# Optimization experiments

Measured on AMD Instinct MI355X. Metric: run time of the kernel, lower is better.

Reference implementation:

```python
import math
import jax, jax.numpy as jnp
from jax import lax

D_MODEL = 1024
BATCH = 16
SEQ = 2048
DEPTH = 1

GRID_W = 64
CTX_LEN = 256

N_HEADS = 8
N_KV_HEADS = 2
HEAD_DIM = 128
ATTN_DIM = N_HEADS * HEAD_DIM
KV_DIM = N_KV_HEADS * HEAD_DIM
Q_BLOCK = 128
ROPE_THETA = 10000.0
ROPE_AXIS_DIM = HEAD_DIM // 2

SSM_DIM = 512
SSM_GROUP = 16
N_SSM_GROUPS = SSM_DIM // SSM_GROUP
SSM_STATE = 64
N_DIRECTIONS = 2
DT_MIN = 1e-3
DT_MAX = 1e-1

N_BRANCHES = 2
Q_END = ATTN_DIM
K_END = Q_END + KV_DIM
V_END = K_END + KV_DIM
U_END = V_END + SSM_DIM
D_IN = U_END + N_BRANCHES * D_MODEL

D_FF = 2816
CONV_W = 3

N_MOD = 6
EPS = 1e-6


def _rmsnorm(x, w):
    xf = x.astype(jnp.float32)
    y = xf * lax.rsqrt(jnp.mean(xf * xf, axis=-1, keepdims=True) + EPS)
    return (y * w.astype(jnp.float32)).astype(x.dtype)


def _modulate(h, shift, scale):
    return h * (1.0 + scale) + shift


def _heads(t, n_heads):
    b, l, _ = t.shape
    return t.reshape(b, l, n_heads, HEAD_DIM).transpose(0, 2, 1, 3)


def _tokens(t):
    b, n, l, dh = t.shape
    return t.transpose(0, 2, 1, 3).reshape(b, l, n * dh)


def _rope_tables(rows, cols):
    inv_freq = ROPE_THETA ** (-jnp.arange(0, ROPE_AXIS_DIM, 2, dtype=jnp.float32) / ROPE_AXIS_DIM)
    ang = jnp.concatenate([rows[:, None] * inv_freq, cols[:, None] * inv_freq], axis=-1)
    return jnp.cos(ang), jnp.sin(ang)


def _apply_rope(t, cos, sin):
    tf = t.astype(jnp.float32).reshape(*t.shape[:-1], HEAD_DIM // 2, 2)
    t0, t1 = tf[..., 0], tf[..., 1]
    out = jnp.stack([t0 * cos - t1 * sin, t0 * sin + t1 * cos], axis=-1)
    return out.reshape(t.shape).astype(t.dtype)


def _gqa_sweep(q, k, v):
    b, h, lq, dh = q.shape
    rep = h // N_KV_HEADS
    nblk = lq // Q_BLOCK
    qb = jnp.moveaxis(q.reshape(b, N_KV_HEADS, rep, nblk, Q_BLOCK, dh), 3, 0)
    scale = 1.0 / math.sqrt(HEAD_DIM)

    def one_block(q_blk):
        s = jnp.einsum('bkgqd,bktd->bkgqt', q_blk, k).astype(jnp.float32) * scale
        p = jax.nn.softmax(s, axis=-1).astype(v.dtype)
        return jnp.einsum('bkgqt,bktd->bkgqd', p, v)

    o = lax.map(one_block, qb)
    return jnp.moveaxis(o, 0, 3).reshape(b, h, lq, dh)


def _zoh(lam_re, lam_im, log_dt, b_re, b_im):
    lam_re = lam_re.astype(jnp.float32)
    lam_im = lam_im.astype(jnp.float32)
    b_re = b_re.astype(jnp.float32)
    b_im = b_im.astype(jnp.float32)
    dt = jnp.exp(log_dt.astype(jnp.float32))[:, None]
    mag = jnp.exp(lam_re * dt)
    ang = lam_im * dt
    abar_re = mag * jnp.cos(ang)
    abar_im = mag * jnp.sin(ang)
    den = lam_re * lam_re + lam_im * lam_im
    nr = abar_re - 1.0
    ni = abar_im
    f_re = (nr * lam_re + ni * lam_im) / den
    f_im = (ni * lam_re - nr * lam_im) / den
    bbar_re = f_re[..., None] * b_re - f_im[..., None] * b_im
    bbar_im = f_re[..., None] * b_im + f_im[..., None] * b_re
    return abar_re, abar_im, bbar_re, bbar_im


def _ssm_combine(first, second):
    a_re, a_im, x_re, x_im = first
    b_re, b_im, y_re, y_im = second
    return (a_re * b_re - a_im * b_im,
            a_re * b_im + a_im * b_re,
            b_re * x_re - b_im * x_im + y_re,
            b_re * x_im + b_im * x_re + y_im)


def _s5_direction(u_ctx, u_lat, lam_re, lam_im, log_dt, b_re, b_im, reverse):
    abar_re, abar_im, bbar_re, bbar_im = _zoh(lam_re, lam_im, log_dt, b_re, b_im)

    def drive(u):
        return (jnp.einsum('blgp,gnp->blgn', u, bbar_re),
                jnp.einsum('blgp,gnp->blgn', u, bbar_im))

    def scan(bu_re, bu_im):
        l = bu_re.shape[1]
        a_re = jnp.broadcast_to(abar_re, (1, l) + abar_re.shape)
        a_im = jnp.broadcast_to(abar_im, (1, l) + abar_im.shape)
        _, _, s_re, s_im = lax.associative_scan(
            _ssm_combine, (a_re, a_im, bu_re, bu_im), reverse=reverse, axis=1)
        return s_re, s_im

    ctx_end = 0 if reverse else -1
    lat_start = -1 if reverse else 0
    sc_re, sc_im = scan(*drive(u_ctx))
    s0_re, s0_im = sc_re[:, ctx_end], sc_im[:, ctx_end]
    bl_re, bl_im = drive(u_lat)
    bl_re = bl_re.at[:, lat_start].add(abar_re * s0_re - abar_im * s0_im)
    bl_im = bl_im.at[:, lat_start].add(abar_re * s0_im + abar_im * s0_re)
    sl_re, sl_im = scan(bl_re, bl_im)
    return sl_re, sl_im, sc_re, sc_im


def _s5_readout(s_re, s_im, c_re, c_im):
    y = (jnp.einsum('blgn,gpn->blgp', s_re, c_re.astype(jnp.float32))
         - jnp.einsum('blgn,gpn->blgp', s_im, c_im.astype(jnp.float32)))
    return y.reshape(y.shape[0], y.shape[1], SSM_DIM)


def _s5_bidirectional(u_lat, u_ctx, lam_re, lam_im, log_dt, b_re, b_im, c_re, c_im, d_skip, with_ctx_out):
    b, l, _ = u_lat.shape
    lc = u_ctx.shape[1]
    ul = u_lat.astype(jnp.float32).reshape(b, l, N_SSM_GROUPS, SSM_GROUP)
    uc = u_ctx.astype(jnp.float32).reshape(b, lc, N_SSM_GROUPS, SSM_GROUP)
    d = d_skip.astype(jnp.float32)
    y_lat = u_lat.astype(jnp.float32) * d
    ctx_terms = [u_ctx.astype(jnp.float32) * d] if with_ctx_out else []
    for direction in range(N_DIRECTIONS):
        sl_re, sl_im, sc_re, sc_im = _s5_direction(
            uc, ul, lam_re[direction], lam_im[direction], log_dt[direction],
            b_re[direction], b_im[direction], reverse=(direction == 1))
        y_lat = y_lat + _s5_readout(sl_re, sl_im, c_re[direction], c_im[direction])
        if with_ctx_out:
            ctx_terms.append(_s5_readout(sc_re, sc_im, c_re[direction], c_im[direction]))
    y_ctx = sum(ctx_terms).astype(u_ctx.dtype) if with_ctx_out else None
    return y_lat.astype(u_lat.dtype), y_ctx


def _merge_branches(attn_tok, ssm_tok, g, w_attn_br, w_glu, w_out):
    p_attn = attn_tok @ w_attn_br
    glu_a, glu_b = jnp.split(jax.nn.gelu(ssm_tok) @ w_glu, 2, axis=-1)
    p_ssm = glu_a * jax.nn.sigmoid(glu_b)
    g_attn, g_ssm = jnp.split(g, N_BRANCHES, axis=-1)
    return (jax.nn.sigmoid(g_attn) * p_attn + jax.nn.sigmoid(g_ssm) * p_ssm) @ w_out


def _conv_ffn(h, w_up, conv_w, conv_b, w_down):
    z = h @ w_up
    l = z.shape[1]
    pad = CONV_W // 2
    zp = jnp.pad(z, ((0, 0), (pad, pad), (0, 0)))
    z = sum(zp[:, j:j + l] * conv_w[j] for j in range(CONV_W)) + conv_b
    val, gate = jnp.split(z, 2, axis=-1)
    return (jax.nn.silu(gate) * val) @ w_down


def setup_inputs(seed: int = 0) -> dict:
    key = jax.random.key(seed)
    ks = jax.random.split(key, 32)
    f32 = jnp.float32
    G, N, P = N_SSM_GROUPS, SSM_STATE, SSM_GROUP

    def nrm(k, shape, scale):
        return jax.random.normal(k, shape, f32) * scale

    n_idx = jnp.arange(N, dtype=f32)
    lam_re = -0.5 + nrm(ks[10], (DEPTH, N_DIRECTIONS, G, N), 0.01)
    lam_im = math.pi * n_idx + nrm(ks[11], (DEPTH, N_DIRECTIONS, G, N), 0.01)
    log_dt = jax.random.uniform(ks[12], (DEPTH, N_DIRECTIONS, G), f32,
                                math.log(DT_MIN), math.log(DT_MAX))
    return {
        'x': nrm(ks[0], (BATCH, SEQ, D_MODEL), 1.0),
        'c': nrm(ks[1], (BATCH, D_MODEL), 1.0),
        'ctx': nrm(ks[2], (BATCH, CTX_LEN, D_MODEL), 1.0),
        'c_ctx': nrm(ks[3], (D_MODEL,), 1.0),
        'w_mod': nrm(ks[4], (DEPTH, D_MODEL, N_MOD * D_MODEL), 0.5 * D_MODEL ** -0.5),
        'b_mod': nrm(ks[5], (DEPTH, N_MOD * D_MODEL), 0.02),
        'norm1_w': 1.0 + nrm(ks[6], (DEPTH, D_MODEL), 0.02),
        'norm2_w': 1.0 + nrm(ks[7], (DEPTH, D_MODEL), 0.02),
        'w_in': nrm(ks[8], (DEPTH, D_MODEL, D_IN), D_MODEL ** -0.5),
        'q_norm_w': 1.0 + nrm(ks[9], (DEPTH, HEAD_DIM), 0.02),
        'k_norm_w': 1.0 + nrm(ks[13], (DEPTH, HEAD_DIM), 0.02),
        'w_attn_br': nrm(ks[14], (DEPTH, ATTN_DIM, D_MODEL), ATTN_DIM ** -0.5),
        'ssm_lambda_re': lam_re,
        'ssm_lambda_im': lam_im,
        'ssm_log_dt': log_dt,
        'ssm_b_re': nrm(ks[15], (DEPTH, N_DIRECTIONS, G, N, P), (2 * P) ** -0.5),
        'ssm_b_im': nrm(ks[16], (DEPTH, N_DIRECTIONS, G, N, P), (2 * P) ** -0.5),
        'ssm_c_re': nrm(ks[17], (DEPTH, N_DIRECTIONS, G, P, N), (2 * N) ** -0.5),
        'ssm_c_im': nrm(ks[18], (DEPTH, N_DIRECTIONS, G, P, N), (2 * N) ** -0.5),
        'ssm_d': nrm(ks[19], (DEPTH, SSM_DIM), 1.0),
        'w_glu': nrm(ks[20], (DEPTH, SSM_DIM, 2 * D_MODEL), SSM_DIM ** -0.5),
        'w_out': nrm(ks[21], (DEPTH, D_MODEL, D_MODEL), D_MODEL ** -0.5),
        'w_up': nrm(ks[22], (DEPTH, D_MODEL, 2 * D_FF), D_MODEL ** -0.5),
        'conv_w': nrm(ks[23], (DEPTH, CONV_W, 2 * D_FF), CONV_W ** -0.5),
        'conv_b': nrm(ks[24], (DEPTH, 2 * D_FF), 0.02),
        'w_down': nrm(ks[25], (DEPTH, D_FF, D_MODEL), D_FF ** -0.5),
        'final_norm_w': 1.0 + nrm(ks[26], (D_MODEL,), 0.02),
    }


def reference(x, c, ctx, c_ctx, w_mod, b_mod, norm1_w, norm2_w, w_in, q_norm_w, k_norm_w,
              w_attn_br, ssm_lambda_re, ssm_lambda_im, ssm_log_dt, ssm_b_re, ssm_b_im,
              ssm_c_re, ssm_c_im, ssm_d, w_glu, w_out, w_up, conv_w, conv_b, w_down,
              final_norm_w):
    l = x.shape[1]
    ROWS = l // GRID_W
    rows = jnp.repeat(jnp.arange(ROWS, dtype=jnp.float32), GRID_W)
    cols = jnp.tile(jnp.arange(GRID_W, dtype=jnp.float32), ROWS)
    cos, sin = _rope_tables(rows, cols)

    for layer in range(DEPTH):
        update_ctx = layer < DEPTH - 1
        mod = jax.nn.silu(c) @ w_mod[layer] + b_mod[layer]
        mod_c = jax.nn.silu(c_ctx) @ w_mod[layer] + b_mod[layer]
        sh1, sc1, g1, sh2, sc2, g2 = jnp.split(mod[:, None, :], N_MOD, axis=-1)
        csh1, csc1, cg1, csh2, csc2, cg2 = jnp.split(mod_c, N_MOD, axis=-1)
        w_in_l = w_in[layer]

        h = _modulate(_rmsnorm(x, norm1_w[layer]), sh1, sc1)
        hc = _modulate(_rmsnorm(ctx, norm1_w[layer]), csh1, csc1)
        q, k, v, u, g = jnp.split(h @ w_in_l, (Q_END, K_END, V_END, U_END), axis=-1)
        kc, vc, uc = jnp.split(hc @ w_in_l[:, Q_END:U_END], (KV_DIM, 2 * KV_DIM), axis=-1)

        q = _apply_rope(_rmsnorm(_heads(q, N_HEADS), q_norm_w[layer]), cos, sin)
        k = _apply_rope(_rmsnorm(_heads(k, N_KV_HEADS), k_norm_w[layer]), cos, sin)
        v = _heads(v, N_KV_HEADS)
        kc = _rmsnorm(_heads(kc, N_KV_HEADS), k_norm_w[layer])
        vc = _heads(vc, N_KV_HEADS)
        attn_tok = _tokens(_gqa_sweep(q, jnp.concatenate([kc, k], axis=2),
                                      jnp.concatenate([vc, v], axis=2)))

        y_ssm, y_ssm_c = _s5_bidirectional(
            u, uc, ssm_lambda_re[layer], ssm_lambda_im[layer], ssm_log_dt[layer],
            ssm_b_re[layer], ssm_b_im[layer], ssm_c_re[layer], ssm_c_im[layer], ssm_d[layer],
            with_ctx_out=update_ctx)

        x_mix = _merge_branches(attn_tok, y_ssm, g, w_attn_br[layer], w_glu[layer], w_out[layer])
        x = x + g1 * x_mix

        h2 = _modulate(_rmsnorm(x, norm2_w[layer]), sh2, sc2)
# ... rest of the reference not shown
```

## Files before the change

kernel.hip:

```cpp
#include <hip/hip_runtime.h>
#include <cstdio>
#include <cstdint>

typedef unsigned short bf16_t;
typedef short bf16x8 __attribute__((ext_vector_type(8)));
typedef short s16x4 __attribute__((ext_vector_type(4)));
typedef float f32x4 __attribute__((ext_vector_type(4)));
typedef float f32x16 __attribute__((ext_vector_type(16)));
typedef unsigned u32x4 __attribute__((ext_vector_type(4)));
typedef unsigned u32x2 __attribute__((ext_vector_type(2)));
typedef float f32x2 __attribute__((ext_vector_type(2)));

constexpr int NB = 16, SEQ = 2048, DM = 1024, LC = 256, LKV = LC + SEQ;
constexpr int ML = NB * SEQ, MC = NB * LC, MT = ML + MC;
constexpr int DIN = 4096, DFF = 2816, NUP = 2 * DFF;
constexpr int NG = 32, NS = 64, PG = 16;
constexpr int TCH = 32, NCH = SEQ / TCH, KCAT = TCH * PG + 256;
constexpr int UROWS = 1280;
constexpr float EPS = 1e-6f;

constexpr size_t MiB = 1u << 20;
constexpr size_t WS_CTL = 0, WS_MOD = 1 * MiB;
constexpr size_t WS_WIN = 16 * MiB, WS_WBR = 24 * MiB, WS_WGLU = 26 * MiB, WS_WOUT = 28 * MiB, WS_WUP = 30 * MiB, WS_WDN = 41 * MiB;
constexpr size_t WS_H = 48 * MiB;
// ... 254 lines not shown
#define PG8_STAGE(bufoff, gbase, voff) do { _Pragma("unroll") for (int _i = 0; _i < 2; ++_i) \
        __builtin_amdgcn_global_load_lds((const unsigned*)((const char*)(gbase) + (voff)[_i]), (LAS unsigned*)(lds + (bufoff) + ldsw + _i * 8192), 16, 0, 0); } while (0)
#define PG8_LDA(dst, b, h) do { _Pragma("unroll") for (int m = 0; m < 4; ++m) _Pragma("unroll") for (int k = 0; k < 2; ++k) dst[m][k] = *(const LAS bf16x8*)(lds + PG8_SA(b, h) + aoff + m * 2048 + k * 1024); } while (0)
#define PG8_LDB(dst, b, h) do { _Pragma("unroll") for (int n = 0; n < 2; ++n) _Pragma("unroll") for (int k = 0; k < 2; ++k) dst[n][k] = *(const LAS bf16x8*)(lds + PG8_SB(b, h) + boff + n * 2048 + k * 1024); } while (0)
#define PG8_MMA(ai, bj, At, Bt) do { __builtin_amdgcn_s_setprio(1); _Pragma("unroll") for (int m = 0; m < 4; ++m) _Pragma("unroll") for (int n = 0; n < 2; ++n) _Pragma("unroll") for (int k = 0; k < 2; ++k) \
        acc[ai][bj][m][n] = __builtin_amdgcn_mfma_f32_16x16x32_bf16(Bt[n][k], At[m][k], acc[ai][bj][m][n], 0, 0, 0); __builtin_amdgcn_s_setprio(0); } while (0)
#define PG8_WAIT_V(n) asm volatile("s_waitcnt vmcnt(" #n ")" ::: "memory")
#define PG8_WAIT_L(n) asm volatile("s_waitcnt lgkmcnt(" #n ")" ::: "memory")
#define PG8_BAR __builtin_amdgcn_s_barrier()
#define PG8_SCHED __builtin_amdgcn_sched_barrier(0)
    Unit cur, nxt; int ui = 0;
    if (!S.next(0, cur)) return;
    f32x4 acc[2][2][4][2];
#pragma unroll
    for (int a = 0; a < 2; ++a)
#pragma unroll
        for (int b = 0; b < 2; ++b)
#pragma unroll
            for (int m = 0; m < 4; ++m)
#pragma unroll
                for (int n = 0; n < 2; ++n) acc[a][b][m][n] = (f32x4){0.f, 0.f, 0.f, 0.f};
    bf16x8 At[4][2], B0[2][2], B1[2][2];
    const char* cA = (const char*)g.A + (size_t)cur.grp * g.a_grp + (size_t)cur.pm * tstepA; const char* cB = (const char*)g.Bt + (size_t)cur.grp * g.b_grp + (size_t)cur.pn * tstepB;
    if constexpr (SP2) {
        PG8_STAGE(PG8_SB(0, 0), cB, voffB); PG8_STAGE(PG8_SB(0, 1), cB + hstepB, voffB); PG8_STAGE(PG8_SA(0, 0), cA, voffA); PG8_STAGE(PG8_SA(0, 1), cA + hstepA, voffA);
        if (wr == 1) PG8_BAR;
        PG8_WAIT_V(2); PG8_BAR;
        PG8_STAGE(PG8_SB(1, 0), cB + kstep, voffB); PG8_STAGE(PG8_SA(1, 0), cA + kstepA, voffA); PG8_STAGE(PG8_SB(1, 1), cB + hstepB + kstep, voffB);
        PG8_WAIT_V(6); PG8_BAR;
    } else {
        PG8_STAGE(PG8_SB(0, 0), cB, voffB); PG8_STAGE(PG8_SA(0, 0), cA, voffA); PG8_STAGE(PG8_SB(0, 1), cB + hstepB, voffB); PG8_STAGE(PG8_SA(0, 1), cA + hstepA, voffA);
        if (wr == 1) PG8_BAR;
        PG8_WAIT_V(4); PG8_BAR;
        PG8_STAGE(PG8_SB(1, 0), cB + kstep, voffB); PG8_STAGE(PG8_SA(1, 0), cA + kstepA, voffA); PG8_STAGE(PG8_SB(1, 1), cB + hstepB + kstep, voffB);
        PG8_WAIT_V(6); PG8_BAR;
    }
    for (;;) {
        const bool has_next = S.next(ui + 1, nxt);
        const char* nA = has_next ? (const char*)g.A + (size_t)nxt.grp * g.a_grp + (size_t)nxt.pm * tstepA : cA; const char* nB = has_next ? (const char*)g.Bt + (size_t)nxt.grp * g.b_grp + (size_t)nxt.pn * tstepB : cB;
        for (int t = 0; t < nt; t += 2) {
            const bool last = (t == nt - 2);
            const char* a1 = cA + (size_t)(t + 1) * kstepA;
            const char* a2 = last ? nA : cA + (size_t)(t + 2) * kstepA; const char* b2 = last ? nB : cB + (size_t)(t + 2) * kstep;
            const char* a3 = a2 + kstepA; const char* b3 = b2 + kstep;
            if constexpr (SP2) {
            PG8_LDB(B0, 0, 0); PG8_LDB(B1, 0, 1); PG8_SCHED; PG8_LDA(At, 0, 0); PG8_STAGE(PG8_SA(1, 1), a1 + hstepA, voffA);
// ... 4 lines not shown
            PG8_WAIT_V(8); PG8_WAIT_L(0); PG8_BAR; PG8_MMA(0, 0, At, B0); PG8_MMA(0, 1, At, B1); PG8_BAR; PG8_SCHED;
            PG8_LDA(At, 1, 1); PG8_STAGE(PG8_SB(1, 0), b3, voffB); PG8_STAGE(PG8_SB(1, 1), b3 + hstepB, voffB); PG8_STAGE(PG8_SA(1, 0), a3, voffA);
            PG8_WAIT_V(8); PG8_WAIT_L(0); PG8_BAR; PG8_MMA(1, 0, At, B0); PG8_MMA(1, 1, At, B1); PG8_BAR; PG8_SCHED;
            } else {
            PG8_LDB(B0, 0, 0); PG8_SCHED; PG8_LDA(At, 0, 0); PG8_STAGE(PG8_SA(1, 1), a1 + hstepA, voffA);
            PG8_WAIT_L(8); PG8_BAR; PG8_WAIT_L(0); PG8_MMA(0, 0, At, B0); PG8_BAR; PG8_SCHED;
            PG8_LDB(B1, 0, 1); PG8_STAGE(PG8_SB(0, 0), b2, voffB);
            PG8_BAR; PG8_WAIT_L(0); PG8_MMA(0, 1, At, B1); PG8_BAR;
            PG8_LDA(At, 0, 1); PG8_STAGE(PG8_SA(0, 0), a2, voffA);
            PG8_BAR; PG8_WAIT_L(0); PG8_MMA(1, 0, At, B0); PG8_BAR; PG8_SCHED;
            PG8_STAGE(PG8_SB(0, 1), b2 + hstepB, voffB);
            PG8_WAIT_V(6); PG8_BAR; PG8_MMA(1, 1, At, B1); PG8_BAR;
            PG8_LDB(B0, 1, 0); PG8_SCHED; PG8_LDA(At, 1, 0); PG8_STAGE(PG8_SA(0, 1), a2 + hstepA, voffA);
            PG8_WAIT_L(8); PG8_BAR; PG8_WAIT_L(0); PG8_MMA(0, 0, At, B0); PG8_BAR; PG8_SCHED;
            PG8_LDB(B1, 1, 1); PG8_STAGE(PG8_SB(1, 0), b3, voffB);
            PG8_BAR; PG8_WAIT_L(0); PG8_MMA(0, 1, At, B1); PG8_BAR;
            PG8_LDA(At, 1, 1); PG8_STAGE(PG8_SA(1, 0), a3, voffA);
            PG8_BAR; PG8_WAIT_L(0); PG8_MMA(1, 0, At, B0); PG8_BAR; PG8_SCHED;
            PG8_STAGE(PG8_SB(1, 1), b3 + hstepB, voffB);
            PG8_WAIT_V(6); PG8_BAR; PG8_MMA(1, 1, At, B1); PG8_BAR;
            }
        }
        if constexpr (ALIGN_EPI) { if (wr == 0) PG8_BAR; }
        E(acc, cur, wr, wc, fr, fq);
        if (!has_next) break;
#pragma unroll
        for (int a = 0; a < 2; ++a)
#pragma unroll
            for (int b = 0; b < 2; ++b)
#pragma unroll
                for (int m = 0; m < 4; ++m)
#pragma unroll
                    for (int n = 0; n < 2; ++n) acc[a][b][m][n] = (f32x4){0.f, 0.f, 0.f, 0.f};
        cur = nxt; cA = nA; cB = nB; ++ui;
        if constexpr (ALIGN_EPI) { if (wr == 1) PG8_BAR; }
    }
    PG8_WAIT_V(0);
    if constexpr (!ALIGN_EPI) { if (wr == 0) PG8_BAR; }
    PG8_BAR;
#undef PG8_SA
#undef PG8_SB
#undef PG8_STAGE
#undef PG8_LDA
#undef PG8_LDB
#undef PG8_MMA
#undef PG8_WAIT_V
#undef PG8_WAIT_L
#undef PG8_BAR
#undef PG8_SCHED
}
}

#define XB_TMO      128
#define XB_XCNT(j)  (256  + 64 * (j))
#define XB_XSUB(j)  (1280 + 64 * (j))
#define XB_XGEN(j)  (2304 + 64 * (j))
#define XB_TOP      3328
// ... 87 lines not shown
}
__device__ __forceinline__ void norm_mod_rows4(const float* __restrict__ src, const float* __restrict__ w, const float* __restrict__ sh, const float* __restrict__ sc, bf16_t* __restrict__ dst, int lane) {
    f32x4 v[4][4]; float ss[4];
#pragma unroll
    for (int r = 0; r < 4; ++r)
#pragma unroll
        for (int j = 0; j < 4; ++j) v[r][j] = *(const f32x4*)(src + (size_t)r * DM + j * 256 + lane * 4);
#pragma unroll
    for (int r = 0; r < 4; ++r) { float s = 0.f;
#pragma unroll
        for (int j = 0; j < 4; ++j) s += (v[r][j][0] * v[r][j][0] + v[r][j][1] * v[r][j][1]) + (v[r][j][2] * v[r][j][2] + v[r][j][3] * v[r][j][3]);
        ss[r] = s; }
#pragma unroll
    for (int o = 1; o < 64; o <<= 1) {
#pragma unroll
        for (int r = 0; r < 4; ++r) ss[r] += __shfl_xor(ss[r], o); }
#pragma unroll
    for (int r = 0; r < 4; ++r) ss[r] = rsqrtf(ss[r] * (1.f / DM) + EPS);
#pragma unroll
    for (int j = 0; j < 4; ++j) { const int k = j * 256 + lane * 4; const f32x4 ww = *(const f32x4*)(w + k), s1 = *(const f32x4*)(sc + k) + 1.f, s0 = *(const f32x4*)(sh + k);
#pragma unroll
        for (int r = 0; r < 4; ++r) { const f32x4 y = (v[r][j] * ss[r] * ww) * s1 + s0; u32x2 o; o.x = pk2(y[0], y[1]); o.y = pk2(y[2], y[3]); *(u32x2*)(dst + (size_t)r * DM + k) = o; } }
}
__device__ __forceinline__ float xf_id(float v) { return v; }
struct EpiAfast {
    static constexpr bool PERM = true;
    bf16_t *Q, *Kb, *Vb, *Ucat, *SG; const float *qnw, *knw; LAS float* SS;
    __device__ __forceinline__ void operator()(const f32x4 (&acc)[2][2][4][2], const pg8::Unit& u, int wr, int wc, int fr, int fq) const {
        using namespace pg8;
        const int row0 = u.pm * BM + wr * 64 + fr, cl = wc * 32 + 8 * fq;
        const bool lat = u.pm < ML / 256;
        if (u.pn < 5) {
            const bool isq = u.pn < 4; const float* nw = isq ? qnw : knw;
#pragma unroll
            for (int ai = 0; ai < 2; ++ai)
#pragma unroll
                for (int m = 0; m < 4; ++m)
#pragma unroll
                    for (int bj = 0; bj < 2; ++bj) { const f32x4 v0 = acc[ai][bj][m][0], v1 = acc[ai][bj][m][1];
                        float s = (v0[0] * v0[0] + v0[1] * v0[1]) + (v0[2] * v0[2] + v0[3] * v0[3]) + (v1[0] * v1[0] + v1[1] * v1[1]) + (v1[2] * v1[2] + v1[3] * v1[3]);
                        s += __shfl_xor(s, 16); s += __shfl_xor(s, 32);
                        if (fq == 0) SS[((ai * HALF + wr * 64 + m * 16 + fr) * 2 + bj) * 4 + wc] = s; }
            asm volatile("s_waitcnt lgkmcnt(0)" ::: "memory"); __builtin_amdgcn_s_barrier(); asm volatile("" ::: "memory");
            const f32x4 w0 = *(const f32x4*)(nw + cl), w1 = *(const f32x4*)(nw + cl + 4);
            float invf[4];
#pragma unroll
            for (int e = 0; e < 4; ++e) invf[e] = exp2f(-(float)(2 * (((cl >> 1) + e) & 31)) * (13.287712379549449f / 64.f));
#pragma unroll
            for (int ai = 0; ai < 2; ++ai)
#pragma unroll
                for (int m = 0; m < 4; ++m) { const int row = row0 + ai * HALF + m * 16;
// ... 5 lines not shown
#pragma unroll
                        for (int e = 0; e < 4; ++e) { cs[e] = 1.f; sn[e] = 0.f; } }
                    bf16_t* rp = isq ? Q + (size_t)row * 1024 + u.pn * 256 + cl
                                     : Kb + ((size_t)(lat ? (row / SEQ) * LKV + LC + (row % SEQ) : ((row - ML) / LC) * LKV + ((row - ML) % LC))) * 256 + cl;
#pragma unroll
                    for (int bj = 0; bj < 2; ++bj) {
                        const f32x4 p = *(const LAS f32x4*)(SS + ((ai * HALF + wr * 64 + m * 16 + fr) * 2 + bj) * 4);
                        const float rs = rsqrtf(((p[0] + p[1]) + (p[2] + p[3])) * (1.f / 128.f) + EPS);
                        const f32x4 y0 = acc[ai][bj][m][0] * rs * w0, y1 = acc[ai][bj][m][1] * rs * w1;
                        u32x4 w; w.x = cvt_pk_bf16(y0[0] * cs[0] - y0[1] * sn[0], y0[0] * sn[0] + y0[1] * cs[0]); w.y = cvt_pk_bf16(y0[2] * cs[1] - y0[3] * sn[1], y0[2] * sn[1] + y0[3] * cs[1]);
                        w.z = cvt_pk_bf16(y1[0] * cs[2] - y1[1] * sn[2], y1[0] * sn[2] + y1[1] * cs[2]); w.w = cvt_pk_bf16(y1[2] * cs[3] - y1[3] * sn[3], y1[2] * sn[3] + y1[3] * cs[3]);
                        *(u32x4*)(rp + bj * 128) = w; } }
        }
        else if (u.pn == 5) {
            EPI_ROWS_BF16(Vb + ((size_t)(lat ? (row / SEQ) * LKV + LC + (row % SEQ) : ((row - ML) / LC) * LKV + ((row - ML) % LC))) * 256 + cl, 128, xf_id); }
        else if (u.pn < 8) { const int ch0 = (u.pn - 6) * 256 + cl;
            if (lat) { EPI_ROWS_BF16(Ucat + ucat_idx(row / SEQ, row % SEQ, ch0), (size_t)8 * UROWS * KCAT, xf_id); }
            else { EPI_ROWS_BF16(Ucat + ucat_ctx_idx((row - ML) / LC, (row - ML) % LC, ch0), (size_t)8 * UROWS * KCAT, xf_id); } }
        else { EPI_ROWS_BF16(SG + (size_t)row * 2048 + (u.pn - 8) * 256 + cl, 128, sigmoidf_); }
    }
};
struct EpiStoreFast {
    static constexpr bool PERM = true; bf16_t* O; int ldo;
    __device__ __forceinline__ void operator()(const f32x4 (&acc)[2][2][4][2], const pg8::Unit& u, int wr, int wc, int fr, int fq) const {
        using namespace pg8; const int row0 = u.pm * BM + wr * 64 + fr, cl = u.pn * BM + wc * 32 + 8 * fq;
        EPI_ROWS_BF16(O + (size_t)row * ldo + cl, 128, xf_id);
    }
};
__device__ __forceinline__ void unpack8(const u32x4 w, float (&f)[8]) {
    f[0] = __uint_as_float(w.x << 16); f[1] = __uint_as_float(w.x & 0xffff0000u); f[2] = __uint_as_float(w.y << 16); f[3] = __uint_as_float(w.y & 0xffff0000u);
    f[4] = __uint_as_float(w.z << 16); f[5] = __uint_as_float(w.z & 0xffff0000u); f[6] = __uint_as_float(w.w << 16); f[7] = __uint_as_float(w.w & 0xffff0000u);
}
struct EpiGluPair {
    static constexpr bool PERM = true; const bf16_t* SG; bf16_t* PS;
    __device__ __forceinline__ void operator()(const f32x4 (&acc)[2][2][4][2], const pg8::Unit& u, int wr, int wc, int fr, int fq) const {
        using namespace pg8; const int row0 = u.pm * BM + wr * 64 + fr, c0 = u.pn * 128 + wc * 32 + 8 * fq;
#pragma unroll
        for (int ai = 0; ai < 2; ++ai)
#pragma unroll
            for (int m = 0; m < 4; ++m) { const int row = row0 + ai * HALF + m * 16; float gs[8], r[8];
                unpack8(*(const u32x4*)(SG + (size_t)row * 2048 + 1024 + c0), gs);
#pragma unroll
                for (int j = 0; j < 8; ++j) { const float av = (j < 4) ? acc[ai][0][m][0][j & 3] : acc[ai][0][m][1][j & 3], bv = (j < 4) ? acc[ai][1][m][0][j & 3] : acc[ai][1][m][1][j & 3]; r[j] = gs[j] * av * sigmoidf_(bv); }
                u32x4 w; w.x = cvt_pk_bf16(r[0], r[1]); w.y = cvt_pk_bf16(r[2], r[3]); w.z = cvt_pk_bf16(r[4], r[5]); w.w = cvt_pk_bf16(r[6], r[7]);
                *(u32x4*)(PS + (size_t)row * 1024 + c0) = w; }
    }
};
struct EpiMergeFast {
    static constexpr bool PERM = true; const bf16_t *SG, *GLU; bf16_t* MG;
    __device__ __forceinline__ void operator()(const f32x4 (&acc)[2][2][4][2], const pg8::Unit& u, int wr, int wc, int fr, int fq) const {
        using namespace pg8; const int row0 = u.pm * BM + wr * 64 + fr, cl = u.pn * BM + wc * 32 + 8 * fq;
#pragma unroll
        for (int ai = 0; ai < 2; ++ai)
#pragma unroll
            for (int m = 0; m < 4; ++m) { const int row = row0 + ai * HALF + m * 16;
#pragma unroll
                for (int bj = 0; bj < 2; ++bj) { const size_t o2 = (size_t)row * 2048 + cl + bj * 128;
                    float ga[8], ps[8], r[8];
                    unpack8(*(const u32x4*)(SG + o2), ga); unpack8(*(const u32x4*)(GLU + (size_t)row * 1024 + cl + bj * 128), ps);
#pragma unroll
                    for (int j = 0; j < 8; ++j) { const float v = (j < 4) ? acc[ai][bj][m][0][j & 3] : acc[ai][bj][m][1][j & 3]; r[j] = ga[j] * v + ps[j]; }
                    u32x4 w; w.x = cvt_pk_bf16(r[0], r[1]); w.y = cvt_pk_bf16(r[2], r[3]); w.z = cvt_pk_bf16(r[4], r[5]); w.w = cvt_pk_bf16(r[6], r[7]);
                    *(u32x4*)(MG + (size_t)row * 1024 + cl + bj * 128) = w; } }
    }
};
struct EpiResidFast {
    static constexpr bool PERM = false; const float* base; float* out; const float* gate;
    __device__ __forceinline__ void operator()(const f32x4 (&acc)[2][2][4][2], const pg8::Unit& u, int wr, int wc, int fr, int fq) const {
        using namespace pg8; const int row0 = u.pm * BM + wr * 64 + fr, col0 = u.pn * BM + wc * 32 + 4 * fq;
        const float* gp = gate + (size_t)((u.pm * BM) / SEQ) * 6144 + col0;
        f32x4 gv[2][2];
#pragma unroll
        for (int bj = 0; bj < 2; ++bj)
#pragma unroll
            for (int n = 0; n < 2; ++n) gv[bj][n] = *(const f32x4*)(gp + bj * HALF + n * 16);
#pragma unroll
        for (int ai = 0; ai < 2; ++ai)
#pragma unroll
            for (int m = 0; m < 4; ++m) { const size_t off = (size_t)(row0 + ai * HALF + m * 16) * 1024 + col0;
#pragma unroll
                for (int bj = 0; bj < 2; ++bj)
#pragma unroll
                    for (int n = 0; n < 2; ++n) { const f32x4 bs = *(const f32x4*)(base + off + bj * HALF + n * 16); *(f32x4*)(out + off + bj * HALF + n * 16) = bs + gv[bj][n] * acc[ai][bj][m][n]; }
                asm volatile("" ::: "memory"); }
    }
};
template <int CTRL> __device__ __forceinline__ float dppf(float x) { return __builtin_bit_cast(float, __builtin_amdgcn_update_dpp(0, __builtin_bit_cast(int, x), CTRL, 0xf, 0xf, false)); }
struct EpiUpConv {
    static constexpr bool PERM = true;
    bf16_t* A; float* HALO; const float* cw; const float* cb; LAS float* Bd; LAS float* Pm;
    __device__ __forceinline__ void operator()(const f32x4 (&acc)[2][2][4][2], const pg8::Unit& u, int wr, int wc, int fr, int fq) const {
        using namespace pg8;
        const int x0 = wc * 32 + 8 * fq;
        if (fr == 0) {
#pragma unroll
            for (int ai = 0; ai < 2; ++ai)
#pragma unroll
                for (int bj = 0; bj < 2; ++bj)
#pragma unroll
                    for (int n = 0; n < 2; ++n) *(LAS f32x4*)(Bd + (ai * 4 + wr * 2) * 256 + bj * 128 + x0 + 4 * n) = acc[ai][bj][0][n]; }
        if (fr == 15) {
#pragma unroll
            for (int ai = 0; ai < 2; ++ai)
#pragma unroll
                for (int bj = 0; bj < 2; ++bj)
#pragma unroll
                    for (int n = 0; n < 2; ++n) *(LAS f32x4*)(Bd + (ai * 4 + wr * 2 + 1) * 256 + bj * 128 + x0 + 4 * n) = acc[ai][bj][3][n]; }
        {
          const int p = wr * 4 + wc, xx = (fq * 16 + fr) * 2, c = u.pn * 128 + xx;
          const float* sp = p < 3 ? cw + p * NUP + c : p == 3 ? cb + c : p < 7 ? cw + (p - 4) * NUP + DFF + c : cb + DFF + c;
          const f32x2 v = *(const f32x2*)sp; Pm[p * 128 + xx] = v.x; Pm[p * 128 + xx + 1] = v.y; }
        asm volatile("s_waitcnt lgkmcnt(0)" ::: "memory"); __builtin_amdgcn_s_barrier(); asm volatile("" ::: "memory");
        const int cbase = u.pn * 128 + x0;
        float* hz = HALO + ((size_t)(u.pm * 22 + u.pn) * 4) * 256;
#pragma unroll
        for (int ai = 0; ai < 2; ++ai) {
            const int blk = 2 * ai + wr;
            const LAS float* pbp = Bd + (((blk - 1) >> 1) * 4 + ((blk - 1) & 1) * 2 + 1) * 256 + x0;
            const LAS float* nbp = Bd + (((blk + 1) >> 1) * 4 + ((blk + 1) & 1) * 2) * 256 + x0;
#pragma unroll
            for (int n = 0; n < 2; ++n) {
                const int c = cbase + 4 * n;
                const LAS float* pp = Pm + x0 + 4 * n;
                float o[4][4];
#pragma unroll
                for (int j = 0; j < 4; ++j) {
                    const float w0v = pp[j], w1v = pp[128 + j], w2v = pp[256 + j], bv = pp[384 + j], w0g = pp[512 + j], w1g = pp[640 + j], w2g = pp[768 + j], bg = pp[896 + j];
                    float pbv = 0.f, pbg = 0.f, nbv = 0.f, nbg = 0.f;
                    if (blk > 0) { pbv = pbp[4 * n + j]; pbg = pbp[128 + 4 * n + j]; }
                    if (blk < 3) { nbv = nbp[4 * n + j]; nbg = nbp[128 + 4 * n + j]; }
                    float zv[4], zg[4], rv[4], rg[4], lv[4], lg[4];
#pragma unroll
                    for (int m = 0; m < 4; ++m) { zv[m] = acc[ai][0][m][n][j]; zg[m] = acc[ai][1][m][n][j]; rv[m] = dppf<0x121>(zv[m]); rg[m] = dppf<0x121>(zg[m]); lv[m] = dppf<0x12F>(zv[m]); lg[m] = dppf<0x12F>(zg[m]); }
#pragma unroll
// ... 25 lines not shown
            A[(size_t)(pm * 256 + (rk == 0 ? 0 : 255)) * DFF + c] = f2bf(siluf_(gate) * val); }
    }
}
__device__ __forceinline__ int sidx(int d, int ri, int n) { return d * 128 + ri * 64 + n; }
__device__ __forceinline__ void s5_tables_block(const S5In& P, int g, int qr, bf16_t* __restrict__ W1, bf16_t* __restrict__ B3, float* __restrict__ A32, LAS unsigned char* lds, int tid) {
    LAS float* BBs = (LAS float*)lds;
    LAS float* PWs = BBs + 4096;
    LAS float* CCs = PWs + 66 * 130;
    LAS float* KT = CCs + 32 * 130;
    if (tid < 128) {
        const int d = tid >> 6, n = tid & 63, dg = d * NG + g;
        const float dt = expf(P.ldt[dg]), lr = P.lre[dg * NS + n], li = P.lim[dg * NS + n];
        const float mag = expf(lr * dt), ang = li * dt, are = mag * cosf(ang), aim = mag * sinf(ang);
        const float den = lr * lr + li * li, nr = are - 1.f, ni = aim, fre = (nr * lr + ni * li) / den, fim = (ni * lr - nr * li) / den;
#pragma unroll
        for (int q = 0; q < PG; ++q) { const float br = P.bre[((size_t)dg * NS + n) * PG + q], bi = P.bim[((size_t)dg * NS + n) * PG + q];
            BBs[((d * 64 + n) * 16 + q) * 2] = fre * br - fim * bi; BBs[((d * 64 + n) * 16 + q) * 2 + 1] = fre * bi + fim * br; }
        double pr = 1.0, pi = 0.0; const double ar = (double)are, ai = (double)aim;
        for (int k = 0; k <= 32; ++k) { PWs[(d * 33 + k) * 130 + n * 2] = (float)pr; PWs[(d * 33 + k) * 130 + n * 2 + 1] = (float)pi; const double t0 = pr * ar - pi * ai, t1 = pr * ai + pi * ar; pr = t0; pi = t1; }
        if (qr == 0) { A32[(dg * NS + n) * 2] = PWs[(d * 33 + 32) * 130 + n * 2]; A32[(dg * NS + n) * 2 + 1] = PWs[(d * 33 + 32) * 130 + n * 2 + 1]; }
    }
    for (int i = tid; i < 2048; i += 512) { const int d = i >> 10, p = (i >> 6) & 15, n = i & 63; CCs[(i >> 6) * 130 + (i & 63) * 2] = P.cre[((size_t)(d * NG + g) * PG + p) * NS + n]; CCs[(i >> 6) * 130 + (i & 63) * 2 + 1] = P.cim[((size_t)(d * NG + g) * PG + p) * NS + n]; }
    __syncthreads();
    for (int it = tid; it < 2 * 32 * 16; it += 512) { const int d = it >> 9, lag = (it >> 4) & 31, p = it & 15; float acc[16];
#pragma unroll
        for (int q = 0; q < 16; ++q) acc[q] = 0.f;
        for (int n = 0; n < 64; ++n) { const float cr = CCs[(d * 16 + p) * 130 + n * 2], ci = CCs[(d * 16 + p) * 130 + n * 2 + 1], pr = PWs[(d * 33 + lag) * 130 + n * 2], pi = PWs[(d * 33 + lag) * 130 + n * 2 + 1];
            const float xr = cr * pr - ci * pi, xi = cr * pi + ci * pr; const LAS float* bb = BBs + ((d * 64 + n) * 16) * 2;
#pragma unroll
            for (int q = 0; q < 16; ++q) acc[q] += xr * bb[2 * q] - xi * bb[2 * q + 1]; }
#pragma unroll
        for (int q = 0; q < 16; ++q) KT[(d * 32 + lag) * 260 + p * 16 + q] = acc[q]; }
    __syncthreads();
    for (int ch = tid; ch < 128 * 96; ch += 512) { const int r = ch / 96, cc = ch % 96, j = qr * 8 + (r >> 4), p = r & 15; float v[8];
        if (cc < 64) { const int i = cc >> 1, q0 = (cc & 1) * 8, lag = j - i;
#pragma unroll
            for (int e = 0; e < 8; ++e) { const int q = q0 + e; float x;
                if (lag > 0) x = KT[lag * 260 + p * 16 + q]; else if (lag < 0) x = KT[(32 - lag) * 260 + p * 16 + q];
                else x = KT[p * 16 + q] + KT[32 * 260 + p * 16 + q] + (q == p ? P.dsk[g * PG + p] : 0.f);
                v[e] = x; } }
        else { const int s0 = (cc - 64) * 8, d = s0 >> 7, ri = (s0 >> 6) & 1, n0 = s0 & 63, k = d == 0 ? j + 1 : 32 - j;
#pragma unroll
            for (int e = 0; e < 8; ++e) { const int n = n0 + e; const float cr = CCs[(d * 16 + p) * 130 + n * 2], ci = CCs[(d * 16 + p) * 130 + n * 2 + 1], pr = PWs[(d * 33 + k) * 130 + n * 2], pi = PWs[(d * 33 + k) * 130 + n * 2 + 1];
                v[e] = ri == 0 ? (cr * pr - ci * pi) : -(cr * pi + ci * pr); } }
        u32x4 w; w.x = pk2(v[0], v[1]); w.y = pk2(v[2], v[3]); w.z = pk2(v[4], v[5]); w.w = pk2(v[6], v[7]);
        *(u32x4*)(B3 + ((size_t)(g * 512 + j * 16 + p)) * KCAT + cc * 8) = w; }
    { const int d = qr >> 1, ri = qr & 1;
      for (int ch = tid; ch < 64 * 64; ch += 512) { const int n = ch >> 6, cc = ch & 63, i = cc >> 1, q0 = (cc & 1) * 8, k = d == 0 ? 31 - i : i; float v[8];
          const float pr = PWs[(d * 33 + k) * 130 + n * 2], pi = PWs[(d * 33 + k) * 130 + n * 2 + 1];
#pragma unroll
          for (int e = 0; e < 8; ++e) { const float br = BBs[((d * 64 + n) * 16 + q0 + e) * 2], bi = BBs[((d * 64 + n) * 16 + q0 + e) * 2 + 1]; v[e] = ri == 0 ? (pr * br - pi * bi) : (pr * bi + pi * br); }
          u32x4 w; w.x = pk2(v[0], v[1]); w.y = pk2(v[2], v[3]); w.z = pk2(v[4], v[5]); w.w = pk2(v[6], v[7]);
          *(u32x4*)(W1 + ((size_t)(g * 256 + qr * 64 + n)) * 512 + cc * 8) = w; } }
    __syncthreads();
}
struct EpiS1 {
    static constexpr bool PERM = false; float* L;
    __device__ __forceinline__ void operator()(const f32x4 (&acc)[2][2][4][2], const pg8::Unit& u, int wr, int wc, int fr, int fq) const {
        using namespace pg8; const int row0 = u.pm * BM + wr * 64 + fr, col0 = wc * 32 + 4 * fq;
#pragma unroll
        for (int ai = 0; ai < 2; ++ai)
#pragma unroll
            for (int m = 0; m < 4; ++m) { float* rp = L + ((size_t)u.grp * UROWS + row0 + ai * HALF + m * 16) * 256 + col0;
#pragma unroll
                for (int bj = 0; bj < 2; ++bj)
#pragma unroll
                    for (int n = 0; n < 2; ++n) *(f32x4*)(rp + bj * HALF + n * 16) = acc[ai][bj][m][n]; }
    }
};
struct EpiS3 {
    static constexpr bool PERM = true; bf16_t* SSM;
    __device__ __forceinline__ void operator()(const f32x4 (&acc)[2][2][4][2], const pg8::Unit& u, int wr, int wc, int fr, int fq) const {
        using namespace pg8; const int row0 = u.pm * BM + wr * 64 + fr, cl = u.pn * BM + wc * 32 + 8 * fq;
        EPI_ROWS_BF16(SSM + ((size_t)(u.grp * 1024 + row)) * 512 + cl, 128, gelu_tanh);
    }
};
struct OrderS1 { int G, c; __device__ __forceinline__ bool next(int i, pg8::Unit& u) const { const int L = i * G + c; if (L >= NG * 5) return false; u.grp = L / 5; u.pm = L % 5; u.pn = 0; return true; } };
struct OrderOne { pg8::Unit u0; __device__ __forceinline__ bool next(int i, pg8::Unit& u) const { if (i != 0) return false; u = u0; return true; } };
template <int MODE> struct EpiResNorm {
    static constexpr bool PERM = false;
    const float* base; float* out; const float* gate; const float* fw; unsigned* xs; unsigned* cnt; LAS float* P;
    bf16_t* H2; const float* sh; const float* sc;
    __device__ __forceinline__ void operator()(f32x4 (&acc)[2][2][4][2], const pg8::Unit& u, int wr, int wc, int fr, int fq) const {
        using namespace pg8; const int row0 = u.pm * BM + wr * 64 + fr, col0 = u.pn * BM + wc * 32 + 4 * fq;
        const int wid = wr * 4 + wc, lane = fq * 16 + fr;
        { const float* gp = gate + (size_t)((u.pm * BM) / SEQ) * 6144 + col0; f32x4 gv[2][2];
#pragma unroll
          for (int bj = 0; bj < 2; ++bj)
#pragma unroll
              for (int n = 0; n < 2; ++n) gv[bj][n] = *(const f32x4*)(gp + bj * HALF + n * 16);
#pragma unroll
          for (int ai = 0; ai < 2; ++ai)
#pragma unroll
              for (int m = 0; m < 4; ++m) { const size_t off = (size_t)(row0 + ai * HALF + m * 16) * 1024 + col0; float s = 0.f;
#pragma unroll
                  for (int bj = 0; bj < 2; ++bj)
#pragma unroll
                      for (int n = 0; n < 2; ++n) { const f32x4 x = *(const f32x4*)(base + off + bj * HALF + n * 16) + gv[bj][n] * acc[ai][bj][m][n]; acc[ai][bj][m][n] = x; s += (x[0] * x[0] + x[1] * x[1]) + (x[2] * x[2] + x[3] * x[3]);
                          if (MODE == 1) *(f32x4*)(out + off + bj * HALF + n * 16) = x; }
                  s += __shfl_xor(s, 16); s += __shfl_xor(s, 32);
                  if (fq == 0) P[(ai * HALF + wr * 64 + m * 16 + fr) * 4 + wc] = s; } }
        asm volatile("s_waitcnt lgkmcnt(0)" ::: "memory"); __builtin_amdgcn_s_barrier(); asm volatile("" ::: "memory");
        const int prow = wid * 32 + (lane & 31);
        if (lane < 32) { const f32x4 p = *(const LAS f32x4*)(P + prow * 4);
            __hip_atomic_store(xs + ((size_t)(u.pm * BM + prow)) * 4 + u.pn, __float_as_uint((p[0] + p[1]) + (p[2] + p[3])), __ATOMIC_RELAXED, __HIP_MEMORY_SCOPE_AGENT); }
        asm volatile("s_waitcnt vmcnt(0)" ::: "memory");
// ... 264 lines not shown
```

Baseline: 1.769 ms.

## Prefetch epilogue conv parameters before GEMM mainloop and register-block S5 kernel build

Adds a per-epilogue 'pre' hook so the up-projection conv epilogue loads its conv weights and biases from global memory before the GEMM mainloop, instead of stalling on them inside the epilogue. Other epilogues get an empty pre struct. The S5 kernel-table construction loop is also restructured so each thread computes two lags at once, reusing the C and B loads from LDS. The changes cost extra registers across the mainloop and change the loop trip structure.

```diff
diff --git a/kernel.hip b/kernel.hip
--- a/kernel.hip
+++ b/kernel.hip
@@ -300,6 +300,7 @@
                 for (int n = 0; n < 2; ++n) acc[a][b][m][n] = (f32x4){0.f, 0.f, 0.f, 0.f};
     bf16x8 At[4][2], B0[2][2], B1[2][2];
     const char* cA = (const char*)g.A + (size_t)cur.grp * g.a_grp + (size_t)cur.pm * tstepA; const char* cB = (const char*)g.Bt + (size_t)cur.grp * g.b_grp + (size_t)cur.pn * tstepB;
+    typename Epi::Pre pre = E.pre(cur, wid, lane);
     if constexpr (SP2) {
         PG8_STAGE(PG8_SB(0, 0), cB, voffB); PG8_STAGE(PG8_SB(0, 1), cB + hstepB, voffB); PG8_STAGE(PG8_SA(0, 0), cA, voffA); PG8_STAGE(PG8_SA(0, 1), cA + hstepA, voffA);
         if (wr == 1) PG8_BAR;
@@ -350,7 +351,7 @@
             }
         }
         if constexpr (ALIGN_EPI) { if (wr == 0) PG8_BAR; }
-        E(acc, cur, wr, wc, fr, fq);
+        E(acc, cur, wr, wc, fr, fq, pre);
         if (!has_next) break;
 #pragma unroll
         for (int a = 0; a < 2; ++a)
@@ -361,6 +362,7 @@
 #pragma unroll
                     for (int n = 0; n < 2; ++n) acc[a][b][m][n] = (f32x4){0.f, 0.f, 0.f, 0.f};
         cur = nxt; cA = nA; cB = nB; ++ui;
+        pre = E.pre(cur, wid, lane);
         if constexpr (ALIGN_EPI) { if (wr == 1) PG8_BAR; }
     }
     PG8_WAIT_V(0);
@@ -494,11 +496,14 @@
 #pragma unroll
         for (int r = 0; r < 4; ++r) { const f32x4 y = (v[r][j] * ss[r] * ww) * s1 + s0; u32x2 o; o.x = pk2(y[0], y[1]); o.y = pk2(y[2], y[3]); *(u32x2*)(dst + (size_t)r * DM + k) = o; } }
 }
+struct NoPre {};
+#define EPI_NOPRE typedef NoPre Pre; __device__ __forceinline__ Pre pre(const pg8::Unit&, int, int) const { return Pre{}; }
 __device__ __forceinline__ float xf_id(float v) { return v; }
 struct EpiAfast {
     static constexpr bool PERM = true;
+    EPI_NOPRE
     bf16_t *Q, *Kb, *Vb, *Ucat, *SG; const float *qnw, *knw; LAS float* SS;
-    __device__ __forceinline__ void operator()(const f32x4 (&acc)[2][2][4][2], const pg8::Unit& u, int wr, int wc, int fr, int fq) const {
+    __device__ __forceinline__ void operator()(const f32x4 (&acc)[2][2][4][2], const pg8::Unit& u, int wr, int wc, int fr, int fq, const Pre& pre_) const {
         using namespace pg8;
         const int row0 = u.pm * BM + wr * 64 + fr, cl = wc * 32 + 8 * fq;
         const bool lat = u.pm < ML / 256;
@@ -550,7 +555,8 @@
 };
 struct EpiStoreFast {
     static constexpr bool PERM = true; bf16_t* O; int ldo;
-    __device__ __forceinline__ void operator()(const f32x4 (&acc)[2][2][4][2], const pg8::Unit& u, int wr, int wc, int fr, int fq) const {
+    EPI_NOPRE
+    __device__ __forceinline__ void operator()(const f32x4 (&acc)[2][2][4][2], const pg8::Unit& u, int wr, int wc, int fr, int fq, const Pre& pre_) const {
         using namespace pg8; const int row0 = u.pm * BM + wr * 64 + fr, cl = u.pn * BM + wc * 32 + 8 * fq;
         EPI_ROWS_BF16(O + (size_t)row * ldo + cl, 128, xf_id);
     }
@@ -561,7 +567,8 @@
 }
 struct EpiGluPair {
     static constexpr bool PERM = true; const bf16_t* SG; bf16_t* PS;
-    __device__ __forceinline__ void operator()(const f32x4 (&acc)[2][2][4][2], const pg8::Unit& u, int wr, int wc, int fr, int fq) const {
+    EPI_NOPRE
+    __device__ __forceinline__ void operator()(const f32x4 (&acc)[2][2][4][2], const pg8::Unit& u, int wr, int wc, int fr, int fq, const Pre& pre_) const {
         using namespace pg8; const int row0 = u.pm * BM + wr * 64 + fr, c0 = u.pn * 128 + wc * 32 + 8 * fq;
 #pragma unroll
         for (int ai = 0; ai < 2; ++ai)
@@ -576,7 +583,8 @@
 };
 struct EpiMergeFast {
     static constexpr bool PERM = true; const bf16_t *SG, *GLU; bf16_t* MG;
-    __device__ __forceinline__ void operator()(const f32x4 (&acc)[2][2][4][2], const pg8::Unit& u, int wr, int wc, int fr, int fq) const {
+    EPI_NOPRE
+    __device__ __forceinline__ void operator()(const f32x4 (&acc)[2][2][4][2], const pg8::Unit& u, int wr, int wc, int fr, int fq, const Pre& pre_) const {
         using namespace pg8; const int row0 = u.pm * BM + wr * 64 + fr, cl = u.pn * BM + wc * 32 + 8 * fq;
 #pragma unroll
         for (int ai = 0; ai < 2; ++ai)
@@ -594,7 +602,8 @@
 };
 struct EpiResidFast {
     static constexpr bool PERM = false; const float* base; float* out; const float* gate;
-    __device__ __forceinline__ void operator()(const f32x4 (&acc)[2][2][4][2], const pg8::Unit& u, int wr, int wc, int fr, int fq) const {
+    EPI_NOPRE
+    __device__ __forceinline__ void operator()(const f32x4 (&acc)[2][2][4][2], const pg8::Unit& u, int wr, int wc, int fr, int fq, const Pre& pre_) const {
         using namespace pg8; const int row0 = u.pm * BM + wr * 64 + fr, col0 = u.pn * BM + wc * 32 + 4 * fq;
         const float* gp = gate + (size_t)((u.pm * BM) / SEQ) * 6144 + col0;
         f32x4 gv[2][2];
@@ -616,8 +625,11 @@
 template <int CTRL> __device__ __forceinline__ float dppf(float x) { return __builtin_bit_cast(float, __builtin_amdgcn_update_dpp(0, __builtin_bit_cast(int, x), CTRL, 0xf, 0xf, false)); }
 struct EpiUpConv {
     static constexpr bool PERM = true;
+    struct Pre { f32x2 v; };
+    __device__ __forceinline__ Pre pre(const pg8::Unit& u, int p, int lane) const { const int c = u.pn * 128 + lane * 2;
+        const float* sp = p < 3 ? cw + p * NUP + c : p == 3 ? cb + c : p < 7 ? cw + (p - 4) * NUP + DFF + c : cb + DFF + c; Pre r; r.v = *(const f32x2*)sp; return r; }
     bf16_t* A; float* HALO; const float* cw; const float* cb; LAS float* Bd; LAS float* Pm;
-    __device__ __forceinline__ void operator()(const f32x4 (&acc)[2][2][4][2], const pg8::Unit& u, int wr, int wc, int fr, int fq) const {
+    __device__ __forceinline__ void operator()(const f32x4 (&acc)[2][2][4][2], const pg8::Unit& u, int wr, int wc, int fr, int fq, const Pre& pre_) const {
         using namespace pg8;
         const int x0 = wc * 32 + 8 * fq;
         if (fr == 0) {
@@ -635,9 +647,7 @@
 #pragma unroll
                     for (int n = 0; n < 2; ++n) *(LAS f32x4*)(Bd + (ai * 4 + wr * 2 + 1) * 256 + bj * 128 + x0 + 4 * n) = acc[ai][bj][3][n]; }
         {
-          const int p = wr * 4 + wc, xx = (fq * 16 + fr) * 2, c = u.pn * 128 + xx;
-          const float* sp = p < 3 ? cw + p * NUP + c : p == 3 ? cb + c : p < 7 ? cw + (p - 4) * NUP + DFF + c : cb + DFF + c;
-          const f32x2 v = *(const f32x2*)sp; Pm[p * 128 + xx] = v.x; Pm[p * 128 + xx + 1] = v.y; }
+          const int p = wr * 4 + wc, xx = (fq * 16 + fr) * 2; Pm[p * 128 + xx] = pre_.v.x; Pm[p * 128 + xx + 1] = pre_.v.y; }
         asm volatile("s_waitcnt lgkmcnt(0)" ::: "memory"); __builtin_amdgcn_s_barrier(); asm volatile("" ::: "memory");
         const int cbase = u.pn * 128 + x0;
         float* hz = HALO + ((size_t)(u.pm * 22 + u.pn) * 4) * 256;
@@ -709,15 +719,17 @@
     }
     for (int i = tid; i < 2048; i += 512) { const int d = i >> 10, p = (i >> 6) & 15, n = i & 63; CCs[(i >> 6) * 130 + (i & 63) * 2] = P.cre[((size_t)(d * NG + g) * PG + p) * NS + n]; CCs[(i >> 6) * 130 + (i & 63) * 2 + 1] = P.cim[((size_t)(d * NG + g) * PG + p) * NS + n]; }
     __syncthreads();
-    for (int it = tid; it < 2 * 32 * 16; it += 512) { const int d = it >> 9, lag = (it >> 4) & 31, p = it & 15; float acc[16];
-#pragma unroll
-        for (int q = 0; q < 16; ++q) acc[q] = 0.f;
-        for (int n = 0; n < 64; ++n) { const float cr = CCs[(d * 16 + p) * 130 + n * 2], ci = CCs[(d * 16 + p) * 130 + n * 2 + 1], pr = PWs[(d * 33 + lag) * 130 + n * 2], pi = PWs[(d * 33 + lag) * 130 + n * 2 + 1];
-            const float xr = cr * pr - ci * pi, xi = cr * pi + ci * pr; const LAS float* bb = BBs + ((d * 64 + n) * 16) * 2;
-#pragma unroll
-            for (int q = 0; q < 16; ++q) acc[q] += xr * bb[2 * q] - xi * bb[2 * q + 1]; }
-#pragma unroll
-        for (int q = 0; q < 16; ++q) KT[(d * 32 + lag) * 260 + p * 16 + q] = acc[q]; }
+    REPS(22) { const int d = tid >> 8, lagA = (tid >> 4) & 15, p = tid & 15; float accA[16], accB[16];
+#pragma unroll
+        for (int q = 0; q < 16; ++q) { accA[q] = 0.f; accB[q] = 0.f; }
+        const LAS float* cp = CCs + (d * 16 + p) * 130; const LAS float* pa = PWs + (d * 33 + lagA) * 130; const LAS float* pb = PWs + (d * 33 + lagA + 16) * 130;
+#pragma unroll 2
+        for (int n = 0; n < 64; ++n) { const float cr = cp[2 * n], ci = cp[2 * n + 1], par = pa[2 * n], pai = pa[2 * n + 1], pbr = pb[2 * n], pbi = pb[2 * n + 1];
+            const float xr = cr * par - ci * pai, xi = cr * pai + ci * par, yr = cr * pbr - ci * pbi, yi = cr * pbi + ci * pbr; const LAS float* bb = BBs + ((d * 64 + n) * 16) * 2;
+#pragma unroll
+            for (int q = 0; q < 16; ++q) { const float br = bb[2 * q], bi = bb[2 * q + 1]; accA[q] += xr * br - xi * bi; accB[q] += yr * br - yi * bi; } }
+#pragma unroll
+        for (int q = 0; q < 16; ++q) { KT[(d * 32 + lagA) * 260 + p * 16 + q] = accA[q]; KT[(d * 32 + lagA + 16) * 260 + p * 16 + q] = accB[q]; } }
     __syncthreads();
     for (int ch = tid; ch < 128 * 96; ch += 512) { const int r = ch / 96, cc = ch % 96, j = qr * 8 + (r >> 4), p = r & 15; float v[8];
         if (cc < 64) { const int i = cc >> 1, q0 = (cc & 1) * 8, lag = j - i;
@@ -743,7 +755,8 @@
 }
 struct EpiS1 {
     static constexpr bool PERM = false; float* L;
-    __device__ __forceinline__ void operator()(const f32x4 (&acc)[2][2][4][2], const pg8::Unit& u, int wr, int wc, int fr, int fq) const {
+    EPI_NOPRE
+    __device__ __forceinline__ void operator()(const f32x4 (&acc)[2][2][4][2], const pg8::Unit& u, int wr, int wc, int fr, int fq, const Pre& pre_) const {
         using namespace pg8; const int row0 = u.pm * BM + wr * 64 + fr, col0 = wc * 32 + 4 * fq;
 #pragma unroll
         for (int ai = 0; ai < 2; ++ai)
@@ -757,7 +770,8 @@
 };
 struct EpiS3 {
     static constexpr bool PERM = true; bf16_t* SSM;
-    __device__ __forceinline__ void operator()(const f32x4 (&acc)[2][2][4][2], const pg8::Unit& u, int wr, int wc, int fr, int fq) const {
+    EPI_NOPRE
+    __device__ __forceinline__ void operator()(const f32x4 (&acc)[2][2][4][2], const pg8::Unit& u, int wr, int wc, int fr, int fq, const Pre& pre_) const {
         using namespace pg8; const int row0 = u.pm * BM + wr * 64 + fr, cl = u.pn * BM + wc * 32 + 8 * fq;
         EPI_ROWS_BF16(SSM + ((size_t)(u.grp * 1024 + row)) * 512 + cl, 128, gelu_tanh);
     }
@@ -766,9 +780,10 @@
 struct OrderOne { pg8::Unit u0; __device__ __forceinline__ bool next(int i, pg8::Unit& u) const { if (i != 0) return false; u = u0; return true; } };
 template <int MODE> struct EpiResNorm {
     static constexpr bool PERM = false;
+    EPI_NOPRE
     const float* base; float* out; const float* gate; const float* fw; unsigned* xs; unsigned* cnt; LAS float* P;
     bf16_t* H2; const float* sh; const float* sc;
-    __device__ __forceinline__ void operator()(f32x4 (&acc)[2][2][4][2], const pg8::Unit& u, int wr, int wc, int fr, int fq) const {
+    __device__ __forceinline__ void operator()(f32x4 (&acc)[2][2][4][2], const pg8::Unit& u, int wr, int wc, int fr, int fq, const Pre& pre_) const {
         using namespace pg8; const int row0 = u.pm * BM + wr * 64 + fr, col0 = u.pn * BM + wc * 32 + 4 * fq;
         const int wid = wr * 4 + wc, lane = fq * 16 + fr;
         { const float* gp = gate + (size_t)((u.pm * BM) / SEQ) * 6144 + col0; f32x4 gv[2][2];
```

Result: no change. 1.761 ms (median of 2 runs) (-0.4%).
